# Kernel optimization log

Measured on AMD Instinct MI355X. Metric: run time of the kernel, lower is better.

## Reference

```python
import math
import jax
import jax.numpy as jnp
from jax import lax

D_MODEL = 1024
BATCH = 32
SEQ = 256
DEPTH = 4
DEC_BATCH = 2
DEC_SEQ = 2048

N_MIXERS = 3
N_GLA = (DEPTH + 2) // 3
N_FN = (DEPTH + 1) // 3
N_HY = DEPTH // 3
EPS = 1e-6

GLA_HEADS = 4
GLA_KEY = D_MODEL // 2
GLA_VAL = D_MODEL
GLA_DK = GLA_KEY // GLA_HEADS
GLA_DV = GLA_VAL // GLA_HEADS
GLA_RANK = 16
GLA_GATE_NORM = 16.0
GLA_CHUNK = 32
GLA_IN = 2 * GLA_KEY + 2 * GLA_VAL + 2 * GLA_RANK

FN_WIDTH = D_MODEL
FN_GROUPS = 4
FN_GC = FN_WIDTH // FN_GROUPS

HY_WIDTH = D_MODEL
HY_ORDER = 2
HY_SHORT = 3
HY_EMB = 33
HY_BANDS = (HY_EMB - 1) // 2
HY_FFN = 64
HY_TARGET = 1e-2
HY_MIN_DECAY = math.log(HY_TARGET) / 1.5
HY_MAX_DECAY = math.log(HY_TARGET) / 0.3


F32 = jnp.float32


def rms_norm(x, g):
    xf = x.astype(F32)
    y = xf * lax.rsqrt(jnp.mean(xf * xf, axis=-1, keepdims=True) + EPS)
    return (y * g.astype(F32)).astype(x.dtype)


def gla_scan(q, k, v, logg, s0):
    bsz, L, H, _ = q.shape
    dv = v.shape[-1]
    n = L // GLA_CHUNK

    def chunks(a):
        return a.reshape(bsz, n, GLA_CHUNK, *a.shape[2:]).swapaxes(0, 1)

    tri = jnp.tril(jnp.ones((GLA_CHUNK, GLA_CHUNK), dtype=bool))[None, :, :, None, None]

    def step(s, inp):
        qi, ki, vi, gi = inp
        bcum = jnp.cumsum(gi, axis=1)
        o_inter = jnp.einsum('bchk,bhkv->bchv', qi * jnp.exp(bcum), s)
        diff = bcum[:, :, None] - bcum[:, None, :]
        dec = jnp.where(tri, jnp.exp(jnp.where(tri, diff, 0.0)), 0.0)
        att = jnp.einsum('bqhk,bshk,bqshk->bhqs', qi.astype(F32), ki.astype(F32), dec)
        o_intra = jnp.einsum('bhqs,bshv->bqhv', att, vi.astype(F32))
        blast = bcum[:, -1]
        s_new = jnp.exp(blast)[..., None] * s + jnp.einsum(
            'bshk,bshv->bhkv', ki * jnp.exp(blast[:, None] - bcum), vi.astype(F32))
        return s_new, o_inter + o_intra

    s_fin, o = lax.scan(step, s0.astype(F32), (chunks(q), chunks(k), chunks(v), chunks(logg)))
    return o.swapaxes(0, 1).reshape(bsz, L, H, dv), s_fin


def gla_mixer(h, w_in, w_dec, b_dec, onorm_g, w_out, s0_f, s0_b):
    bsz, L, _ = h.shape
    proj = h @ w_in
    o1 = GLA_KEY
    o2 = 2 * GLA_KEY
    o3 = o2 + GLA_VAL
    o4 = o3 + GLA_VAL
    o5 = o4 + GLA_RANK
    q = (proj[..., :o1] * GLA_DK ** -0.5).reshape(bsz, L, GLA_HEADS, GLA_DK)
    k = proj[..., o1:o2].reshape(bsz, L, GLA_HEADS, GLA_DK)
    v = proj[..., o2:o3].reshape(bsz, L, GLA_HEADS, GLA_DV)
    r = proj[..., o3:o4]

    def log_decay(lr, d):
        logit = (lr @ w_dec[d] + b_dec[d]).astype(F32)
        return (jax.nn.log_sigmoid(logit) / GLA_GATE_NORM).reshape(bsz, L, GLA_HEADS, GLA_DK)

    g_f = log_decay(proj[..., o4:o5], 0)
    g_b = log_decay(proj[..., o5:], 1)
    o_f, s_f = gla_scan(q, k, v, g_f, s0_f)
    o_b, s_b = gla_scan(jnp.flip(q, 1), jnp.flip(k, 1), jnp.flip(v, 1), jnp.flip(g_b, 1), s0_b)
    o = o_f + jnp.flip(o_b, 1)
    o = o * lax.rsqrt(jnp.mean(o * o, axis=-1, keepdims=True) + EPS) * onorm_g.astype(F32)
    o = o.reshape(bsz, L, GLA_VAL) * jax.nn.silu(r.astype(F32))
    return o.astype(h.dtype) @ w_out, s_f, s_b


def fnet_mixer(h, w_in, w_out):
    bsz, L, _ = h.shape
    proj = h @ w_in
    u, z = proj[..., :FN_WIDTH], proj[..., FN_WIDTH:]
    ug = u.astype(F32).reshape(bsz, L, FN_GROUPS, FN_GC)
    f = jnp.fft.fft2(ug, axes=(1, 3), norm='ortho').real.reshape(bsz, L, FN_WIDTH)
    y = f * jax.nn.silu(z.astype(F32))
    return y.astype(h.dtype) @ w_out


def hyena_filters(L, w1, b1, w2, b2, w3, b3, w4, freq):
    t = jnp.linspace(0.0, 1.0, L, dtype=F32)[:, None]
    w = 2.0 * math.pi * jnp.arange(L, dtype=F32)[:, None] / L
    f = jnp.linspace(1e-4, HY_BANDS - 1, HY_BANDS, dtype=F32)[None, :]
    zpos = jnp.concatenate([t, jnp.cos(f * w), -jnp.sin(f * w)], axis=-1)
    fr = freq.astype(F32)
    a = jnp.sin(fr * (zpos @ w1 + b1))
    a = jnp.sin(fr * (a @ w2 + b2))
    a = jnp.sin(fr * (a @ w3 + b3))
    hf = (a @ w4).astype(F32).reshape(L, HY_ORDER, 2, HY_WIDTH)
    deltas = jnp.abs(jnp.linspace(HY_MIN_DECAY, HY_MAX_DECAY, HY_WIDTH, dtype=F32))
    hf = hf * jnp.exp(-t * deltas)[:, None, None, :]
    fwd, bwd = hf[:, :, 0], hf[:, :, 1]
    two_sided = jnp.concatenate(
        [fwd, jnp.zeros((1, HY_ORDER, HY_WIDTH), F32), jnp.flip(bwd[1:], axis=0)], axis=0)
    return jnp.fft.rfft(two_sided, axis=0)


def long_conv(u, filt_f):
    L = u.shape[1]
    U = jnp.fft.rfft(u, n=2 * L, axis=1)
    return jnp.fft.irfft(U * filt_f[None], n=2 * L, axis=1)[:, :L]


def hyena_mixer(h, w_in, conv_w, conv_b, w1, b1, w2, b2, w3, b3, w4, freq, d_skip, w_out):
    L = h.shape[1]
    proj = h @ w_in
    u, z = proj[..., :3 * HY_WIDTH], proj[..., 3 * HY_WIDTH:]
    up = jnp.pad(u, ((0, 0), (1, 1), (0, 0)))
    u = up[:, :-2] * conv_w[0] + up[:, 1:-1] * conv_w[1] + up[:, 2:] * conv_w[2] + conv_b
    x1, x2, v = jnp.split(u.astype(F32), 3, axis=-1)
    filt_f = hyena_filters(L, w1, b1, w2, b2, w3, b3, w4, freq)
    y = v
    for n, gate in enumerate((x1, x2)):
        y = gate * (long_conv(y, filt_f[:, n]) + y * d_skip[n].astype(F32))
    y = y * jax.nn.silu(z.astype(F32))
    return y.astype(h.dtype) @ w_out


def setup_inputs(seed: int = 0) -> dict:
    key = jax.random.key(seed)
    ks = iter(jax.random.split(key, 40))

    def nrm(shape, scale):
        return jax.random.normal(next(ks), shape, F32) * scale

    D = D_MODEL
    return {
        'x_prompt': nrm((BATCH, SEQ, D), 1.0),
        'x_sample': nrm((DEC_BATCH, DEC_SEQ, D), 1.0),
        'state_gla': nrm((DEC_BATCH, N_GLA, 2, GLA_HEADS, GLA_DK, GLA_DV), 1.0),
        'c': nrm((DEC_BATCH, D), 1.0),
        'c_ctx': nrm((D,), 1.0),
        'mod_w': nrm((DEPTH, D, 3 * D), 0.5 * D ** -0.5),
        'mod_b': nrm((DEPTH, 3 * D), 0.01),
        'norm_g': 1.0 + nrm((DEPTH, D), 0.05),
        'final_norm_g': 1.0 + nrm((D,), 0.05),
        'gla_w_in': nrm((N_GLA, D, GLA_IN), D ** -0.5),
        'gla_w_dec': nrm((N_GLA, 2, GLA_RANK, GLA_KEY), GLA_RANK ** -0.5),
        'gla_b_dec': nrm((N_GLA, 2, GLA_KEY), 0.5),
        'gla_onorm_g': 1.0 + nrm((N_GLA, GLA_DV), 0.05),
        'gla_w_out': nrm((N_GLA, GLA_VAL, D), GLA_VAL ** -0.5),
        'fn_w_in': nrm((N_FN, D, 2 * FN_WIDTH), D ** -0.5),
        'fn_w_out': nrm((N_FN, FN_WIDTH, D), FN_WIDTH ** -0.5),
        'hy_w_in': nrm((N_HY, D, 4 * HY_WIDTH), D ** -0.5),
        'hy_conv_w': nrm((N_HY, HY_SHORT, 3 * HY_WIDTH), HY_SHORT ** -0.5),
        'hy_conv_b': nrm((N_HY, 3 * HY_WIDTH), 0.02),
        'hy_ffn_w1': nrm((N_HY, HY_EMB, HY_FFN), HY_EMB ** -0.5),
        'hy_ffn_b1': nrm((N_HY, HY_FFN), 0.1),
        'hy_ffn_w2': nrm((N_HY, HY_FFN, HY_FFN), HY_FFN ** -0.5),
        'hy_ffn_b2': nrm((N_HY, HY_FFN), 0.1),
        'hy_ffn_w3': nrm((N_HY, HY_FFN, HY_FFN), HY_FFN ** -0.5),
        'hy_ffn_b3': nrm((N_HY, HY_FFN), 0.1),
        'hy_ffn_w4': nrm((N_HY, HY_FFN, HY_ORDER * 2 * HY_WIDTH), 0.1 * HY_FFN ** -0.5),
        'hy_freq': 1.0 + nrm((N_HY, HY_FFN), 0.1),
        'hy_d': nrm((N_HY, HY_ORDER, HY_WIDTH), 0.5),
        'hy_w_out': nrm((N_HY, HY_WIDTH, D), HY_WIDTH ** -0.5),
    }


def reference(x_prompt, x_sample, state_gla, c, c_ctx, mod_w, mod_b, norm_g, final_norm_g,
              gla_w_in, gla_w_dec, gla_b_dec, gla_onorm_g, gla_w_out,
              fn_w_in, fn_w_out,
              hy_w_in, hy_conv_w, hy_conv_b, hy_ffn_w1, hy_ffn_b1, hy_ffn_w2, hy_ffn_b2,
              hy_ffn_w3, hy_ffn_b3, hy_ffn_w4, hy_freq, hy_d, hy_w_out):
    ctx_mod = jnp.einsum('d,lde->le', jax.nn.silu(c_ctx), mod_w) + mod_b
    lat_mod = jnp.einsum('bd,lde->lbe', jax.nn.silu(c), mod_w) + mod_b[:, None]
    xp, xs = x_prompt, x_sample
    new_states = []
    for i in range(DEPTH):
        kind, j = i % N_MIXERS, i // N_MIXERS
        sh_c, sc_c, g_c = jnp.split(ctx_mod[i], 3, axis=-1)
        sh_s, sc_s, g_s = jnp.split(lat_mod[i][:, None, :], 3, axis=-1)
        hp = rms_norm(xp, norm_g[i]) * (1.0 + sc_c) + sh_c
        hs = rms_norm(xs, norm_g[i]) * (1.0 + sc_s) + sh_s
        if kind == 0:
            zero = jnp.zeros((xp.shape[0], GLA_HEADS, GLA_DK, GLA_DV), F32)
            prm = (gla_w_in[j], gla_w_dec[j], gla_b_dec[j], gla_onorm_g[j], gla_w_out[j])
            op, s_f, s_b = gla_mixer(hp, *prm, zero, zero)
            os_, _, _ = gla_mixer(hs, *prm, state_gla[:, j, 0], state_gla[:, j, 1])
            new_states.append(jnp.stack([s_f, s_b], axis=1))
        elif kind == 1:
            op = fnet_mixer(hp, fn_w_in[j], fn_w_out[j])
            os_ = fnet_mixer(hs, fn_w_in[j], fn_w_out[j])
        else:
            prm = (hy_w_in[j], hy_conv_w[j], hy_conv_b[j], hy_ffn_w1[j], hy_ffn_b1[j],
                   hy_ffn_w2[j], hy_ffn_b2[j], hy_ffn_w3[j], hy_ffn_b3[j], hy_ffn_w4[j],
                   hy_freq[j], hy_d[j], hy_w_out[j])
            op = hyena_mixer(hp, *prm)
            os_ = hyena_mixer(hs, *prm)
        xp = xp + g_c * op
        xs = xs + g_s * os_
    y_prompt = rms_norm(xp, final_norm_g)
    y_sample = rms_norm(xs, final_norm_g)
    new_state_gla = jnp.stack(new_states, axis=1).astype(x_prompt.dtype)
    return (y_prompt, y_sample, new_state_gla)
```

## Files before the change

### kernel.hip

```cpp
#include <hip/hip_runtime.h>
#include <hip/hip_cooperative_groups.h>
#include <cstdio>
namespace cg = cooperative_groups;

typedef unsigned short bf16_t;
typedef short bf16x8 __attribute__((ext_vector_type(8)));
typedef float f32x16 __attribute__((ext_vector_type(16)));

#ifndef PROBE
#define PROBE 0
#endif
#define NTOK 12288
#define NCTX 8192
#define DM 1024
#define LCTX 256
#define LLAT 2048
#define NTHR 256
#define SMEM_BYTES 73728
#define LDSS 72
#define TWO_PI 6.283185307179586f

struct Params {
  const float *x_prompt, *x_sample, *state_gla, *c, *c_ctx, *mod_w, *mod_b, *norm_g, *final_norm_g;
  const float *gla_w_in, *gla_w_dec, *gla_b_dec, *gla_onorm_g, *gla_w_out;
  const float *fn_w_in, *fn_w_out;
  const float *hy_w_in, *hy_conv_w, *hy_conv_b, *hy_w1, *hy_b1, *hy_w2, *hy_b2, *hy_w3, *hy_b3, *hy_w4, *hy_freq, *hy_d, *hy_w_out;
  float* out;
  bf16_t* h;
  bf16_t* big;
  float* modv;
  bf16_t* wt_gla_in0; bf16_t* wt_gla_in1; bf16_t* wt_gla_out0; bf16_t* wt_gla_out1;
  bf16_t* wt_fn_in; bf16_t* wt_fn_out; bf16_t* wt_hy_in; bf16_t* wt_hy_out;
  bf16_t* tabA; bf16_t* tabB_ctx; bf16_t* tabB_lat;
  bf16_t* filt_ctx; bf16_t* filt_lat;
  float* filt_a3;
  unsigned* bar;
  int use_cg; int pad;
};

typedef __bf16 bf16n2 __attribute__((ext_vector_type(2)));
typedef float f32n2 __attribute__((ext_vector_type(2)));
__device__ __forceinline__ unsigned pk2(float a, float b) {
  f32n2 v = {a, b};
  return __builtin_bit_cast(unsigned, __builtin_convertvector(v, bf16n2));
}
__device__ __forceinline__ bf16_t f2bf(float x) { return (bf16_t)(pk2(x, 0.f) & 0xffffu); }
__device__ __forceinline__ float bf2f(bf16_t b) { return __uint_as_float(((unsigned)b) << 16); }
__device__ __forceinline__ float siluf(float x) { return x / (1.f + expf(-x)); }
__device__ __forceinline__ float logsigf(float x) { return fminf(x, 0.f) - log1pf(expf(-fabsf(x))); }
__device__ __forceinline__ int opaque_tid() { int t = threadIdx.x; asm volatile("" : "+v"(t)); return t; }
__device__ __forceinline__ int opq(int t) { asm volatile("" : "+v"(t)); return t; }
__device__ __forceinline__ int opaque_bid() { int b = blockIdx.x; asm volatile("" : "+s"(b)); return b; }
__device__ __forceinline__ int first_item_(int bid, int off) {
  int G = gridDim.x;
  return (int)((bid + G - (off % G)) % G);
}
#define first_item(off) first_item_(bid, off)

#define GEMM_BUF (2 * 128 * LDSS)
__device__ __forceinline__ void gemm_tile(const bf16_t* __restrict__ A, long lda, const bf16_t* __restrict__ B, long ldb,
                                          int K, bf16_t* sbase, f32x16 (&acc)[2][2], const int tid) {
  const int lane = tid & 63, wave = tid >> 6;
  const int wm = wave >> 1, wn = wave & 1;
  const int lr = tid >> 3, lc = (tid & 7) * 8;
#pragma unroll
  for (int i = 0; i < 2; ++i)
#pragma unroll
    for (int j = 0; j < 2; ++j)
#pragma unroll
      for (int r = 0; r < 16; ++r) acc[i][j][r] = 0.f;
  const bf16_t* pa = A + (long)lr * lda + lc;
  const bf16_t* pb = B + (long)lr * ldb + lc;
  uint4 xa0, xa1, xa2, xa3, xb0, xb1, xb2, xb3;
  uint4 ya0, ya1, ya2, ya3, yb0, yb1, yb2, yb3;
#define GEMM_GLOAD(S, ko)                                  \
  S##a0 = *(const uint4*)(pa + (ko));                      \
  S##a1 = *(const uint4*)(pa + 32 * lda + (ko));           \
  S##a2 = *(const uint4*)(pa + 64 * lda + (ko));           \
  S##a3 = *(const uint4*)(pa + 96 * lda + (ko));           \
  S##b0 = *(const uint4*)(pb + (ko));                      \
  S##b1 = *(const uint4*)(pb + 32 * ldb + (ko));           \
  S##b2 = *(const uint4*)(pb + 64 * ldb + (ko));           \
  S##b3 = *(const uint4*)(pb + 96 * ldb + (ko));
#define GEMM_LSTORE(S, buf)                                                                      \
  { bf16_t* wa = sbase + (buf) * GEMM_BUF + lr * LDSS + lc; bf16_t* wb = wa + 128 * LDSS;         \
    *(uint4*)(wa) = S##a0; *(uint4*)(wa + 32 * LDSS) = S##a1; *(uint4*)(wa + 64 * LDSS) = S##a2; *(uint4*)(wa + 96 * LDSS) = S##a3; \
    *(uint4*)(wb) = S##b0; *(uint4*)(wb + 32 * LDSS) = S##b1; *(uint4*)(wb + 64 * LDSS) = S##b2; *(uint4*)(wb + 96 * LDSS) = S##b3; }
#define GEMM_COMPUTE(buf)                                                                         \
  { __builtin_amdgcn_s_setprio(1); const bf16_t* ra = sbase + (buf) * GEMM_BUF + (wm * 64 + (lane & 31)) * LDSS + (lane >> 5) * 8; \
    const bf16_t* rb = sbase + (buf) * GEMM_BUF + 128 * LDSS + (wn * 64 + (lane & 31)) * LDSS + (lane >> 5) * 8; \
    _Pragma("unroll") for (int kk = 0; kk < 4; ++kk) {                                            \
      const bf16x8 af0 = *(const bf16x8*)(ra + kk * 16), af1 = *(const bf16x8*)(ra + 32 * LDSS + kk * 16); \
      const bf16x8 bf0 = *(const bf16x8*)(rb + kk * 16), bf1 = *(const bf16x8*)(rb + 32 * LDSS + kk * 16); \
      acc[0][0] = __builtin_amdgcn_mfma_f32_32x32x16_bf16(af0, bf0, acc[0][0], 0, 0, 0);         \
      acc[0][1] = __builtin_amdgcn_mfma_f32_32x32x16_bf16(af0, bf1, acc[0][1], 0, 0, 0);         \
      acc[1][0] = __builtin_amdgcn_mfma_f32_32x32x16_bf16(af1, bf0, acc[1][0], 0, 0, 0);         \
      acc[1][1] = __builtin_amdgcn_mfma_f32_32x32x16_bf16(af1, bf1, acc[1][1], 0, 0, 0);         \
    } __builtin_amdgcn_s_setprio(0); }
  const int nk = K >> 6;
  GEMM_GLOAD(x, 0)
  if (nk > 1) { GEMM_GLOAD(y, 64) }
  __syncthreads();
  GEMM_LSTORE(x, 0)
  if (nk > 2) { GEMM_GLOAD(x, 128) }
  __syncthreads();
  for (int kt = 0; kt < nk; kt += 2) {
    GEMM_COMPUTE(0)
    if (kt + 1 < nk) { GEMM_LSTORE(y, 1) }
    if (kt + 3 < nk) { GEMM_GLOAD(y, (kt + 3) * 64) }
    __syncthreads();
    if (kt + 1 < nk) {
      GEMM_COMPUTE(1)
      if (kt + 2 < nk) { GEMM_LSTORE(x, 0) }
      if (kt + 4 < nk) { GEMM_GLOAD(x, (kt + 4) * 64) }
      __syncthreads();
    }
  }
}

__device__ __forceinline__ void gemm_tile_h(const bf16_t* __restrict__ A, long lda, const bf16_t* __restrict__ B, long ldb,
                                            int K, bf16_t* sbase, f32x16 (&acc)[2], const int tid) {
  const int lane = tid & 63, wave = tid >> 6;
  const int wm = wave >> 1, wn = wave & 1;
  const int lr = tid >> 3, lc = (tid & 7) * 8;
#pragma unroll
  for (int i = 0; i < 2; ++i)
#pragma unroll
    for (int r = 0; r < 16; ++r) acc[i][r] = 0.f;
  const bf16_t* pa = A + (long)lr * lda + lc;
  const bf16_t* pb = B + (long)lr * ldb + lc;
  uint4 xa0, xa1, xa2, xa3, xb0, xb1;
  uint4 ya0, ya1, ya2, ya3, yb0, yb1;
#define GEMMH_GLOAD(S, ko)                                 \
  S##a0 = *(const uint4*)(pa + (ko));                      \
  S##a1 = *(const uint4*)(pa + 32 * lda + (ko));           \
  S##a2 = *(const uint4*)(pa + 64 * lda + (ko));           \
  S##a3 = *(const uint4*)(pa + 96 * lda + (ko));           \
  S##b0 = *(const uint4*)(pb + (ko));                      \
  S##b1 = *(const uint4*)(pb + 32 * ldb + (ko));
#define GEMMH_LSTORE(S, buf)                                                                     \
  { bf16_t* wa = sbase + (buf) * GEMM_BUF + lr * LDSS + lc; bf16_t* wb = wa + 128 * LDSS;         \
    *(uint4*)(wa) = S##a0; *(uint4*)(wa + 32 * LDSS) = S##a1; *(uint4*)(wa + 64 * LDSS) = S##a2; *(uint4*)(wa + 96 * LDSS) = S##a3; \
    *(uint4*)(wb) = S##b0; *(uint4*)(wb + 32 * LDSS) = S##b1; }
#define GEMMH_COMPUTE(buf)                                                                        \
  { const bf16_t* ra = sbase + (buf) * GEMM_BUF + (wm * 64 + (lane & 31)) * LDSS + (lane >> 5) * 8; \
    const bf16_t* rb = sbase + (buf) * GEMM_BUF + 128 * LDSS + (wn * 32 + (lane & 31)) * LDSS + (lane >> 5) * 8; \
    _Pragma("unroll") for (int kk = 0; kk < 4; ++kk) {                                            \
      const bf16x8 af0 = *(const bf16x8*)(ra + kk * 16), af1 = *(const bf16x8*)(ra + 32 * LDSS + kk * 16); \
      const bf16x8 bf0 = *(const bf16x8*)(rb + kk * 16);                                          \
      acc[0] = __builtin_amdgcn_mfma_f32_32x32x16_bf16(af0, bf0, acc[0], 0, 0, 0);               \
      acc[1] = __builtin_amdgcn_mfma_f32_32x32x16_bf16(af1, bf0, acc[1], 0, 0, 0);               \
    } }
  const int nk = K >> 6;
  GEMMH_GLOAD(x, 0)
  if (nk > 1) { GEMMH_GLOAD(y, 64) }
  __syncthreads();
  GEMMH_LSTORE(x, 0)
  if (nk > 2) { GEMMH_GLOAD(x, 128) }
  __syncthreads();
  for (int kt = 0; kt < nk; kt += 2) {
    if (kt + 1 < nk) { GEMMH_LSTORE(y, 1) }
    if (kt + 3 < nk) { GEMMH_GLOAD(y, (kt + 3) * 64) }
    GEMMH_COMPUTE(0)
    __syncthreads();
    if (kt + 1 < nk) {
      if (kt + 2 < nk) { GEMMH_LSTORE(x, 0) }
      if (kt + 4 < nk) { GEMMH_GLOAD(x, (kt + 4) * 64) }
      GEMMH_COMPUTE(1)
      __syncthreads();
    }
  }
}

#define EPI_BEGIN_(ROWEXPR)                                                        \
  {                                                                                \
    const int e_lane = tid & 63, e_wave = tid >> 6;                                \
    const int e_wm = e_wave >> 1, e_wn = e_wave & 1;                               \
    _Pragma("unroll") for (int e_i = 0; e_i < 2; ++e_i)                            \
    _Pragma("unroll") for (int e_j = 0; e_j < 2; ++e_j)                            \
    _Pragma("unroll") for (int e_r = 0; e_r < 16; ++e_r) {                         \
      const int row = ROWEXPR;                                                     \
      const int col = e_wn * 64 + e_j * 32 + (e_lane & 31);                        \
      const float val = acc[e_i][e_j][e_r];
#define EPI_BEGIN EPI_BEGIN_(e_wm * 64 + e_i * 32 + 8 * (e_r >> 2) + 4 * (e_lane >> 5) + (e_r & 3))
#define EPI_BEGIN_OPQ EPI_BEGIN_(opq(e_wm * 64 + e_i * 32 + 8 * (e_r >> 2) + 4 * (e_lane >> 5)) + (e_r & 3))
#define EPI_END }}
#define EPIS_BEGIN                                                                 \
  {                                                                                \
    const int e_lane = tid & 63, e_wave = tid >> 6;                                \
    const int e_rowl = (e_wave >> 1) * 64 + 4 * (e_lane >> 5);                     \
    const int e_coll = (e_wave & 1) * 64 + (e_lane & 31);                          \
    _Pragma("unroll") for (int e_i = 0; e_i < 2; ++e_i)                            \
    _Pragma("unroll") for (int e_j = 0; e_j < 2; ++e_j)                            \
    _Pragma("unroll") for (int e_r = 0; e_r < 16; ++e_r) {                         \
      const int e_rowu = e_i * 32 + 8 * (e_r >> 2) + (e_r & 3);                    \
      const int e_colu = e_j * 32;                                                 \
      const float val = acc[e_i][e_j][e_r];
// ... 234 lines not shown
  wt_transpose_items(p.gla_w_out, p.wt_gla_out0, 1024, 1024, 288, smem);
  wt_transpose_items(p.fn_w_in, p.wt_fn_in, 2048, 2048, 32, smem);
  wt_transpose_items(p.fn_w_out, p.wt_fn_out, 1024, 1024, 32, smem);
  wt_transpose_items(p.hy_w_in, p.wt_hy_in, 4096, 4096, 288, smem);
  wt_transpose_items(p.hy_w_out, p.wt_hy_out, 1024, 1024, 288, smem);
  wt_transpose_items(p.gla_w_in + (long)1024 * 3104, p.wt_gla_in1, 3104, 3200, 32, smem);
  wt_transpose_items(p.gla_w_out + (long)1024 * 1024, p.wt_gla_out1, 1024, 1024, 288, smem);
}

static __device__ __forceinline__ void phase_norm(const Params& p, int layer) {
  const int tid = opaque_tid(); const int bid = opaque_bid(); (void)tid; (void)bid;
  const int lane = tid & 63, wave = tid >> 6;
  const float* g = p.norm_g + layer * 1024;
  const int stride = gridDim.x * 4;
  for (int t0 = bid * 4 + wave; t0 < NTOK; t0 += 2 * stride) {
    float4 v[2][4];
#pragma unroll
    for (int u = 0; u < 2; ++u) {
      const int t = t0 + u * stride;
      if (t < NTOK) {
        const float* xr;
        if (layer == 0) xr = (t < NCTX) ? (p.x_prompt + (long)t * 1024) : (p.x_sample + (long)(t - NCTX) * 1024);
        else xr = p.out + (long)t * 1024;
#pragma unroll
        for (int i = 0; i < 4; ++i) v[u][i] = *(const float4*)(xr + lane * 4 + 256 * i);
      }
    }
#pragma unroll
    for (int u = 0; u < 2; ++u) {
      const int t = t0 + u * stride;
      if (t < NTOK) {
        const float* mv = p.modv + (layer * 3 + tok_which(t)) * 3072;
        float ss = 0.f;
#pragma unroll
        for (int i = 0; i < 4; ++i) ss += v[u][i].x * v[u][i].x + v[u][i].y * v[u][i].y + v[u][i].z * v[u][i].z + v[u][i].w * v[u][i].w;
#pragma unroll
        for (int o = 32; o > 0; o >>= 1) ss += __shfl_xor(ss, o);
        const float rstd = rsqrtf(ss * (1.0f / 1024.0f) + 1e-6f);
#pragma unroll
        for (int i = 0; i < 4; ++i) {
          const int c0 = lane * 4 + 256 * i;
          const float4 gg = *(const float4*)(g + c0);
          const float4 sh = *(const float4*)(mv + c0);
          const float4 sc = *(const float4*)(mv + 1024 + c0);
          uint2 w;
          w.x = pk2((v[u][i].x * rstd * gg.x) * (1.f + sc.x) + sh.x, (v[u][i].y * rstd * gg.y) * (1.f + sc.y) + sh.y);
          w.y = pk2((v[u][i].z * rstd * gg.z) * (1.f + sc.z) + sh.z, (v[u][i].w * rstd * gg.w) * (1.f + sc.w) + sh.w);
          *(uint2*)(p.h + (long)t * 1024 + c0) = w;
        }
      }
    }
  }
}

static __device__ __forceinline__ void phase_final_norm(const Params& p) {
  const int tid = opaque_tid(); const int bid = opaque_bid(); (void)tid; (void)bid;
  const int lane = tid & 63, wave = tid >> 6;
  for (int t = bid * 4 + wave; t < NTOK; t += gridDim.x * 4) {
    float* xr = p.out + (long)t * 1024;
    float4 v[4];
    float ss = 0.f;
#pragma unroll
    for (int i = 0; i < 4; ++i) {
      v[i] = *(const float4*)(xr + lane * 4 + 256 * i);
      ss += v[i].x * v[i].x + v[i].y * v[i].y + v[i].z * v[i].z + v[i].w * v[i].w;
    }
#pragma unroll
    for (int o = 32; o > 0; o >>= 1) ss += __shfl_xor(ss, o);
    const float rstd = rsqrtf(ss * (1.0f / 1024.0f) + 1e-6f);
#pragma unroll
    for (int i = 0; i < 4; ++i) {
      const int c0 = lane * 4 + 256 * i;
      float4 gg = *(const float4*)(p.final_norm_g + c0);
      float4 o;
      o.x = v[i].x * rstd * gg.x; o.y = v[i].y * rstd * gg.y; o.z = v[i].z * rstd * gg.z; o.w = v[i].w * rstd * gg.w;
      *(float4*)(xr + c0) = o;
    }
  }
}

static __device__ __forceinline__ void phase_gemm_out(const Params& p, int layer, const bf16_t* Wt, char* smem, const int dummy) {
  const int tid = opaque_tid(); const int bid = opaque_bid(); (void)tid; (void)bid;
  bf16_t* sA = (bf16_t*)smem;
  float* outp = dummy ? (float*)p.big : p.out;
  const int n_tiles = 96 * 8;
  const int nfull = (gridDim.x == 512) ? 512 : n_tiles;
  const int n_items = nfull + 2 * (n_tiles - nfull);
  for (int item = bid; item < n_items; item += gridDim.x) {
    const bool is_half = item >= nfull;
    const int tile = is_half ? nfull + ((item - nfull) >> 1) : item;
    const int hsel = is_half ? ((item - nfull) & 1) : 0;
    const int mt = tile % 96, nt = tile / 96;
    const int m0 = mt * 128, n0 = nt * 128 + hsel * 64;
    const float* gate = p.modv + (layer * 3 + tok_which(m0)) * 3072 + 2048;
    const float* xsrc = (layer == 0) ? ((m0 < NCTX) ? p.x_prompt : (p.x_sample - (long)NCTX * 1024)) : p.out;
    const int e_lane = tid & 63, e_wave = tid >> 6;
    const int e_wm = e_wave >> 1, e_wn = e_wave & 1;
    if (!is_half) {
      f32x16 acc[2][2];
      gemm_tile(p.h + (long)m0 * 1024, 1024, Wt + (long)n0 * 1024, 1024, 1024, sA, acc, tid);
      float xo[2][2][16];
      const float* xb = xsrc + (long)m0 * 1024 + n0;
      float* ob = outp + (long)m0 * 1024 + n0;
      EPIS_BEGIN
        (void)val;
        const unsigned lo = 4u * (unsigned)(e_rowl * 1024 + e_coll);
        xo[e_i][e_j][e_r] = *(const float*)((const char*)(xb + e_rowu * 1024 + e_colu) + lo);
      EPI_END
      EPIS_BEGIN
        const unsigned lo = 4u * (unsigned)(e_rowl * 1024 + e_coll);
        *(float*)((char*)(ob + e_rowu * 1024 + e_colu) + lo) = xo[e_i][e_j][e_r] + gate[n0 + e_coll + e_colu] * val;
      EPI_END
    } else {
      f32x16 acc[2];
      gemm_tile_h(p.h + (long)m0 * 1024, 1024, Wt + (long)n0 * 1024, 1024, 1024, sA, acc, tid);
      const int n = n0 + e_wn * 32 + (e_lane & 31);
      const float gn = gate[n];
      float xo[2][16];
#pragma unroll
      for (int e_i = 0; e_i < 2; ++e_i)
#pragma unroll
        for (int e_r = 0; e_r < 16; ++e_r) {
          const int row = e_wm * 64 + e_i * 32 + 8 * (e_r >> 2) + 4 * (e_lane >> 5) + (e_r & 3);
          xo[e_i][e_r] = xsrc[(long)(m0 + row) * 1024 + n];
        }
#pragma unroll
      for (int e_i = 0; e_i < 2; ++e_i)
#pragma unroll
        for (int e_r = 0; e_r < 16; ++e_r) {
          const int row = e_wm * 64 + e_i * 32 + 8 * (e_r >> 2) + 4 * (e_lane >> 5) + (e_r & 3);
          outp[(long)(m0 + row) * 1024 + n] = xo[e_i][e_r] + gn * acc[e_i][e_r];
        }
    }
  }
}

#define GLA_PROJ(p) ((p).big)
#define GLA_LR(p) ((float*)((p).big + (long)NTOK * 3072))
#define GLA_OF(p) ((p).big + (long)NTOK * 3072 + (long)NTOK * 64)
#define GLA_OB(p) (GLA_OF(p) + (long)NTOK * 1024)

static __device__ __forceinline__ void phase_gla_in(const Params& p, const bf16_t* Wt, char* smem) {
  const int tid = opaque_tid(); const int bid = opaque_bid(); (void)tid; (void)bid;
  bf16_t* sA = (bf16_t*)smem;
  bf16_t* proj = GLA_PROJ(p);
  float* lrb = GLA_LR(p);
  const int n_tiles = 96 * 25;
  for (int tile = bid; tile < n_tiles; tile += gridDim.x) {
    const int mt = tile % 96, nt = tile / 96;
    const int m0 = mt * 128, n0 = nt * 128;
    f32x16 acc[2][2];
    gemm_tile(p.h + (long)m0 * 1024, 1024, Wt + (long)n0 * 1024, 1024, 1024, sA, acc, tid);
    if (n0 < 3072) {
      bf16_t* tb = proj + (long)m0 * 3072 + n0;
      EPIS_BEGIN
        const unsigned lo = 2u * (unsigned)(e_rowl * 3072 + e_coll);
        *(bf16_t*)((char*)(tb + e_rowu * 3072 + e_colu) + lo) = f2bf(val);
      EPI_END
    } else {
      EPI_BEGIN
        const int t = m0 + row, n = n0 + col;
        if (n < 3104) lrb[(long)t * 32 + (n - 3072)] = val;
      EPI_END
    }
  }
}

#define GLA_IMG1(p) (GLA_OB(p) + (long)NTOK * 1024)
#define GLA_BLAST(p) ((float*)(GLA_IMG1(p) + (long)NTOK * 1024))
static __device__ __forceinline__ void phase_gla_prep(const Params& p, int j, char* smem, const int dummy) {
  const int tid = opaque_tid(); const int bid = opaque_bid();
  float* sLR = (float*)smem;
  bf16_t* proj = GLA_PROJ(p);
  bf16_t* img1 = GLA_IMG1(p);
  const float* lrb = GLA_LR(p);
  float* blast = GLA_BLAST(p);
  const int dkl = tid & 127, dir = tid >> 7;
  for (int it = bid; it < (NTOK / 32) * 4; it += gridDim.x) {
    const int tb = it >> 2, hh = it & 3;
    const int dk = hh * 128 + dkl;
    __syncthreads();
    ((float4*)sLR)[tid] = *(const float4*)(lrb + ((long)tb * 32 + (tid >> 3)) * 32 + (tid & 7) * 4);
    unsigned rqk[32];
    {
      const bf16_t* rp = proj + ((long)tb * 32 + (dir ? 31 : 0)) * 3072 + dk;
      const long rstep = dir ? -3072 : 3072;
#pragma unroll
      for (int s_ = 0; s_ < 32; ++s_) {
        rqk[s_] = (unsigned)rp[0] | ((unsigned)rp[512] << 16);
        rp += rstep;
      }
    }
    float wd[16];
    const float* wdp = p.gla_w_dec + ((long)(j * 2 + dir) * 16) * 512 + dk;
#pragma unroll
    for (int r = 0; r < 16; ++r) wd[r] = wdp[r * 512];
    const float bd = p.gla_b_dec[(j * 2 + dir) * 512 + dk];
    __syncthreads();
    float* sC = sLR + 1024 + tid;
    float run = 0.f;
#pragma unroll
    for (int s_ = 0; s_ < 32; ++s_) {
      const int pos = dir ? 31 - s_ : s_;
      const float4* lp = (const float4*)(sLR + pos * 32 + dir * 16);
      float lg = bd;
#pragma unroll
      for (int r4 = 0; r4 < 4; ++r4) {
        const float4 l4 = lp[r4];
        lg += l4.x * wd[r4 * 4 + 0] + l4.y * wd[r4 * 4 + 1] + l4.z * wd[r4 * 4 + 2] + l4.w * wd[r4 * 4 + 3];
      }
      run += (fminf(lg, 0.f) - __logf(1.f + __expf(-fabsf(lg)))) * (1.0f / 16.0f);
      sC[s_ * 256] = run;
    }
    blast[((long)dir * (NTOK / 32) + tb) * 512 + dk] = run;
    bf16_t* dst = dir ? img1 : (dummy ? GLA_OF(p) : proj);
    const long dstr = (dir || dummy) ? 1024 : 3072;
#pragma unroll
    for (int s_ = 0; s_ < 32; ++s_) {
      const int pos = dir ? 31 - s_ : s_;
      const long tok = (long)tb * 32 + pos;
      const float e0 = sC[s_ * 256] - run;
      const float qs = 0.08838834764831845f * __expf(fminf(e0, 80.f));
      const float ks = __expf(-e0);
      const unsigned o2 = pk2(bf2f((bf16_t)(rqk[s_] & 0xffffu)) * qs, bf2f((bf16_t)(rqk[s_] >> 16)) * ks);
      dst[tok * dstr + dk] = (bf16_t)(o2 & 0xffffu);
      dst[tok * dstr + 512 + dk] = (bf16_t)(o2 >> 16);
    }
  }
}

#define QS 136
#define TS 40
#define GLA_SLOC(p) ((float*)((p).h))
#define GLA_GSEG(p) (((float*)((p).h)) + (long)128 * 128 * 256)
__device__ __forceinline__ int crow_(int r, int hf) { return (r & 3) + 8 * (r >> 2) + 4 * hf; }
// ... 187 lines not shown
    gla_load(0, RA);
    gla_load(1, RB);
    __syncthreads();
    for (int c = 0; c < 8; c += 2) {
      gla_chunk(c, RA);
      gla_chunk(c + 1, RB);
    }
    const int rbo = opq((kh * 64 + 4 * hf) * 256 + vcol);
    if (!lat) {
      float* so = p.out + (long)NTOK * 1024 + ((((long)b * 2 + j) * 2 + dir) * 4 + hh) * 128 * 256 + rbo;
#pragma unroll
      for (int r = 0; r < 16; ++r) {
        so[crow_(r, 0) * 256] = S0[r];
        so[(32 + crow_(r, 0)) * 256] = S1[r];
      }
    } else if (pass == 0) {
      const int ci = (((b * 8 + sidx) * 4 + hh) * 2 + dir);
      float* sl = sloc + (long)ci * 128 * 256 + rbo;
#pragma unroll
      for (int r = 0; r < 16; ++r) {
        sl[crow_(r, 0) * 256] = S0[r];
        sl[(32 + crow_(r, 0)) * 256] = S1[r];
      }
      if (vt == 0 && tid < 128) gseg[ci * 128 + tid] = gsum;
    }
    __syncthreads();
  }
}

static __device__ __forceinline__ void phase_gla_combine(const Params& p, int j) {
  const int tid = opaque_tid(); const int bid = opaque_bid(); (void)tid; (void)bid;
  const int lane = tid & 63, wave = tid >> 6;
  const bf16_t* proj = GLA_PROJ(p);
  const bf16_t* of = GLA_OF(p);
  const bf16_t* ob = GLA_OB(p);
  const float* og = p.gla_onorm_g + j * 256;
  const float4 gg = *(const float4*)(og + lane * 4);
  const int stride = gridDim.x * 4;
  for (int it0 = bid * 4 + wave; it0 < NTOK * 4; it0 += 4 * stride) {
    uint2 a[4], b[4], r[4];
#pragma unroll
    for (int u = 0; u < 4; ++u) {
      const int it = it0 + u * stride;
      if (it < NTOK * 4) {
        const int t = it >> 2, hh = it & 3;
        const long base = (long)t * 1024 + hh * 256 + lane * 4;
        a[u] = *(const uint2*)(of + base);
        b[u] = *(const uint2*)(ob + base);
        r[u] = *(const uint2*)(proj + (long)t * 3072 + 2048 + hh * 256 + lane * 4);
      }
    }
#pragma unroll
    for (int u = 0; u < 4; ++u) {
      const int it = it0 + u * stride;
      if (it < NTOK * 4) {
        const int t = it >> 2, hh = it & 3;
        const long base = (long)t * 1024 + hh * 256 + lane * 4;
        float o[4];
        o[0] = bf2f(a[u].x & 0xffff) + bf2f(b[u].x & 0xffff);
        o[1] = bf2f(a[u].x >> 16) + bf2f(b[u].x >> 16);
        o[2] = bf2f(a[u].y & 0xffff) + bf2f(b[u].y & 0xffff);
        o[3] = bf2f(a[u].y >> 16) + bf2f(b[u].y >> 16);
        const float r0 = bf2f(r[u].x & 0xffff), r1 = bf2f(r[u].x >> 16), r2 = bf2f(r[u].y & 0xffff), r3 = bf2f(r[u].y >> 16);
        float ss = o[0] * o[0] + o[1] * o[1] + o[2] * o[2] + o[3] * o[3];
#pragma unroll
        for (int sft = 32; sft > 0; sft >>= 1) ss += __shfl_xor(ss, sft);
        const float rstd = rsqrtf(ss * (1.0f / 256.0f) + 1e-6f);
        uint2 w;
        w.x = pk2(o[0] * rstd * gg.x * siluf(r0), o[1] * rstd * gg.y * siluf(r1));
        w.y = pk2(o[2] * rstd * gg.z * siluf(r2), o[3] * rstd * gg.w * siluf(r3));
        *(uint2*)(p.h + base) = w;
      }
    }
  }
}

#define FN_PROJ(p) ((p).big)
#define FN_XCS_CTX(p) ((p).big + (long)NTOK * 2048)
#define FN_XCS_LAT(p) (FN_XCS_CTX(p) + (long)NCTX * 2048)

static __device__ __forceinline__ void phase_fn_in(const Params& p, char* smem) {
  const int tid = opaque_tid(); const int bid = opaque_bid(); (void)tid; (void)bid;
  bf16_t* sA = (bf16_t*)smem;
  bf16_t* proj = FN_PROJ(p);
  const int n_tiles = 96 * 16;
  for (int tile = bid; tile < n_tiles; tile += gridDim.x) {
    const int mt = tile % 96, nt = tile / 96;
    const int m0 = mt * 128, n0 = nt * 128;
    f32x16 acc[2][2];
    gemm_tile(p.h + (long)m0 * 1024, 1024, p.wt_fn_in + (long)n0 * 1024, 1024, 1024, sA, acc, tid);
    {
      bf16_t* tb = proj + (long)m0 * 2048 + n0;
      EPIS_BEGIN
        const unsigned lo = 2u * (unsigned)(e_rowl * 2048 + e_coll);
        *(bf16_t*)((char*)(tb + e_rowu * 2048 + e_colu) + lo) = f2bf(val);
      EPI_END
    }
  }
}

static __device__ __forceinline__ void phase_fn_a(const Params& p, char* smem) {
  const int tid = opaque_tid(); const int bid = opaque_bid(); (void)tid; (void)bid;
  bf16_t* sA = (bf16_t*)smem;
  const bf16_t* proj = FN_PROJ(p);
  const int n_tiles = 4 * 96 * 4;
  for (int tile = bid; tile < n_tiles; tile += gridDim.x) {
    const int mt = tile & 3, g = (tile >> 2) & 3, tt = tile >> 4;
    const int m0 = mt * 128, t0 = tt * 128;
    f32x16 acc[2][2];
    gemm_tile(p.tabA + (long)m0 * 256, 256, proj + (long)t0 * 2048 + g * 256, 2048, 256, sA, acc, tid);
    const bool lat = t0 >= NCTX;
    const int L = lat ? LLAT : LCTX;
    const int b = lat ? ((t0 - NCTX) >> 11) : (t0 >> 8);
    const int pos0 = lat ? ((t0 - NCTX) & 2047) : (t0 & 255);
    bf16_t* dst = lat ? FN_XCS_LAT(p) : FN_XCS_CTX(p);
    {
      const int cs = m0 >> 8, co0 = m0 & 255;
      const int ld2 = 2 * L;
      bf16_t* tb = dst + ((long)((b * 4 + g) * 256 + co0)) * ld2 + cs * L + pos0;
      EPIS_BEGIN
        const unsigned lo = 2u * (unsigned)(e_rowl * ld2 + e_coll);
        *(bf16_t*)((char*)(tb + e_rowu * ld2 + e_colu) + lo) = f2bf(val);
      EPI_END
    }
  }
}

static __device__ __forceinline__ void phase_fn_b(const Params& p, char* smem) {
  const int tid = opaque_tid(); const int bid = opaque_bid(); (void)tid; (void)bid;
  bf16_t* sA = (bf16_t*)smem;
  const bf16_t* proj = FN_PROJ(p);
  const int n_lat = 2 * 4 * 16 * 2;
  const int n_ctx = 32 * 4 * 2 * 2;
  const bool rebal = (gridDim.x == 512);
  for (int it_ = bid; it_ < (rebal ? 1024 : n_lat + n_ctx); it_ += gridDim.x) {
    int tile = it_;
    if (rebal) {
      if (it_ < 512) tile = (it_ < 256) ? it_ : (256 + 2 * (it_ - 256));
      else tile = (it_ - 512 < 256) ? -1 : (256 + 2 * (it_ - 768) + 1);
      if (tile < 0) continue;
    }
    int b, g, mt, nt, L, tbase;
    const bf16_t *tab, *xcs;
    if (tile < n_lat) {
      nt = tile & 1; mt = (tile >> 1) & 15; g = (tile >> 5) & 3; b = tile >> 7;
      L = LLAT; tbase = NCTX + b * LLAT; tab = p.tabB_lat; xcs = FN_XCS_LAT(p);
    } else {
      int t2 = tile - n_lat;
      nt = t2 & 1; mt = (t2 >> 1) & 1; g = (t2 >> 2) & 3; b = t2 >> 4;
      L = LCTX; tbase = b * LCTX; tab = p.tabB_ctx; xcs = FN_XCS_CTX(p);
    }
    const int m0 = mt * 128, n0 = nt * 128;
    f32x16 acc[2][2];
    gemm_tile(tab + (long)m0 * (2 * L), 2 * L, xcs + ((long)((b * 4 + g) * 256 + n0)) * (2 * L), 2 * L, 2 * L, sA, acc, tid);
    const float scale = rsqrtf((float)L * 256.0f);
    {
      const int e_lane = tid & 63, e_wave = tid >> 6;
      const int e_wm = e_wave >> 1, e_wn = e_wave & 1;
#pragma unroll
      for (int e_i = 0; e_i < 2; ++e_i)
#pragma unroll
        for (int e_j = 0; e_j < 2; ++e_j) {
          const int rowb = opq(e_wm * 64 + e_i * 32 + 4 * (e_lane >> 5));
          const int ch = g * 256 + n0 + e_wn * 64 + e_j * 32 + (e_lane & 31);
          bf16_t zr[16];
#pragma unroll
          for (int e_r = 0; e_r < 16; ++e_r) zr[e_r] = proj[(long)(tbase + m0 + rowb + 8 * (e_r >> 2) + (e_r & 3)) * 2048 + 1024 + ch];
#pragma unroll
          for (int e_r = 0; e_r < 16; ++e_r)
            p.h[(long)(tbase + m0 + rowb + 8 * (e_r >> 2) + (e_r & 3)) * 1024 + ch] = f2bf(acc[e_i][e_j][e_r] * scale * siluf(bf2f(zr[e_r])));
        }
    }
  }
}

#define HY_UT(p) ((p).big)
#define HY_YT(p) ((p).big + (long)4096 * NTOK)

static __device__ __forceinline__ void phase_hy_in(const Params& p, char* smem) {
  const int tid = opaque_tid(); const int bid = opaque_bid(); (void)tid; (void)bid;
  bf16_t* sA = (bf16_t*)smem;
  bf16_t* uT = HY_UT(p);
  const int n_tiles = 32 * 96;
  for (int tile = bid; tile < n_tiles; tile += gridDim.x) {
    const int nt = tile % 96, mt = tile / 96;
    const int m0 = mt * 128, n0 = nt * 128;
    f32x16 acc[2][2];
    gemm_tile(p.wt_hy_in + (long)m0 * 1024, 1024, p.h + (long)n0 * 1024, 1024, 1024, sA, acc, tid);
    {
      bf16_t* tb = uT + (long)m0 * NTOK + n0;
      EPIS_BEGIN
        const unsigned lo = 2u * (unsigned)(e_rowl * NTOK + e_coll);
        *(bf16_t*)((char*)(tb + e_rowu * NTOK + e_colu) + lo) = f2bf(val);
      EPI_END
    }
  }
}

__device__ __forceinline__ int upad(int pos) { return pos + 8 * (pos >> 5); }
static __device__ __forceinline__ void phase_hy_conv(const Params& p, char* smem) {
  const int tid = opaque_tid(); const int bid = opaque_bid();
  bf16_t* sU = (bf16_t*)smem;
  bf16_t* sX1 = sU + 10240;
  bf16_t* sX2 = sX1 + 8192;
  bf16_t* sR0 = sX2 + 8192;
  bf16_t* sR1 = sR0 + 4128;
  const bf16_t* uT = HY_UT(p);
  bf16_t* yT = HY_YT(p);
  const int lane = tid & 63, wave = tid >> 6, l31 = lane & 31, hf = lane >> 5;
  const int n_items = 1024 + 1024;
  for (int it = bid; it < n_items; it += gridDim.x) {
    const bool lat = it < 1024;
    const int ch = lat ? it : (it - 1024);
    const int L = lat ? LLAT : LCTX;
    const int nb = L >> 5;
    const int tok0 = lat ? NCTX : 0;
    const int ntw = lat ? 1 : 2;
    const bf16_t* filt = (lat ? p.filt_lat : p.filt_ctx);
    __syncthreads();
    for (int pc = 0; pc < ntw; ++pc) {
      const int p0 = pc * 4096 + tid * 16;
      const bool has_l = (p0 & (L - 1)) != 0, has_r = ((p0 + 16) & (L - 1)) != 0;
#pragma unroll
      for (int g = 0; g < 3; ++g) {
        const int f = g * 1024 + ch;
        const bf16_t* row = uT + (long)f * NTOK + tok0 + p0;
        const uint4 v0 = *(const uint4*)row, v1 = *(const uint4*)(row + 8);
        float e[18];
        e[0] = has_l ? bf2f(row[-1]) : 0.f;
        e[17] = has_r ? bf2f(row[16]) : 0.f;
        const unsigned vv[8] = {v0.x, v0.y, v0.z, v0.w, v1.x, v1.y, v1.z, v1.w};
#pragma unroll
        for (int q = 0; q < 8; ++q) { e[1 + 2 * q] = bf2f((bf16_t)(vv[q] & 0xffffu)); e[2 + 2 * q] = bf2f((bf16_t)(vv[q] >> 16)); }
        const float w0 = p.hy_conv_w[f], w1 = p.hy_conv_w[3072 + f], w2 = p.hy_conv_w[6144 + f], bb = p.hy_conv_b[f];
        unsigned o[8];
#pragma unroll
        for (int q = 0; q < 8; ++q) {
          const float a0 = e[2 * q] * w0 + e[2 * q + 1] * w1 + e[2 * q + 2] * w2 + bb;
          const float a1 = e[2 * q + 1] * w0 + e[2 * q + 2] * w1 + e[2 * q + 3] * w2 + bb;
          o[q] = pk2(a0, a1);
        }
        bf16_t* dst = (g == 0) ? (sX1 + p0) : (g == 1) ? (sX2 + p0) : (sU + upad(p0));
        uint4 o0, o1;
        o0.x = o[0]; o0.y = o[1]; o0.z = o[2]; o0.w = o[3];
        o1.x = o[4]; o1.y = o[5]; o1.z = o[6]; o1.w = o[7];
        *(uint4*)dst = o0;
        *(uint4*)(dst + 8) = o1;
      }
    }
    const int xa = (L - 1) - l31 + 8 * hf;
    const bf16_t* Rp = (xa & 1) ? (sR1 - 1) : sR0;
    float y1r[2][16];
    for (int order = 0; order < 2; ++order) {
      const bf16_t* fsrc = filt + ((long)(order * 1024 + ch)) * (2 * L);
      for (int x8 = tid; x8 < (2 * L) / 8; x8 += NTHR) {
        const uint4 v = *(const uint4*)(fsrc + 8 * x8);
        *(uint4*)(sR0 + 8 * x8) = v;
        const unsigned vv[4] = {v.x, v.y, v.z, v.w};
#pragma unroll
        for (int q = 0; q < 4; ++q) {
          if (8 * x8 + 2 * q >= 1) sR1[8 * x8 + 2 * q - 1] = (bf16_t)(vv[q] & 0xffffu);
          sR1[8 * x8 + 2 * q] = (bf16_t)(vv[q] >> 16);
        }
      }
      __syncthreads();
      const float dsk = p.hy_d[order * 1024 + ch];
      const bf16_t* gate = order ? sX2 : sX1;
#pragma unroll
      for (int tt = 0; tt < 2; ++tt) {
        if (tt < ntw) {
          int bt, i_blk, dlo, dhi;
// ... 253 lines not shown
```

Measured before the change: 1.548 ms.

## Prefetch next GEMM tile's first K-slices during current tile's tail

The GEMM tile routine now keeps its staging registers in the caller, so the last iterations of one tile's K loop can issue global loads for the first two K-slices of the block's next tile in the persistent loop. The GLA input, FNet input and Hyena input GEMM phases pass the next tile's pointers, and the next call skips its initial loads when they are already preloaded. This is meant to hide the global-load latency at the start of each tile. The cost is more live registers across the epilogue, which could lower occupancy or cause spills. Separately, the FNet phase-A epilogue is changed from the strided EPIS store macro to a simpler per-element indexed store.

```diff
diff --git a/kernel.hip b/kernel.hip
--- a/kernel.hip
+++ b/kernel.hip
@@ -58,8 +58,12 @@
 #define first_item(off) first_item_(bid, off)
 
 #define GEMM_BUF (2 * 128 * LDSS)
+#define GEMM_STAGE_DECL uint4 g_xa0, g_xa1, g_xa2, g_xa3, g_xb0, g_xb1, g_xb2, g_xb3, g_ya0, g_ya1, g_ya2, g_ya3, g_yb0, g_yb1, g_yb2, g_yb3;
+#define GEMM_STAGE_ARGS g_xa0, g_xa1, g_xa2, g_xa3, g_xb0, g_xb1, g_xb2, g_xb3, g_ya0, g_ya1, g_ya2, g_ya3, g_yb0, g_yb1, g_yb2, g_yb3
 __device__ __forceinline__ void gemm_tile(const bf16_t* __restrict__ A, long lda, const bf16_t* __restrict__ B, long ldb,
-                                          int K, bf16_t* sbase, f32x16 (&acc)[2][2], const int tid) {
+                                          int K, bf16_t* sbase, f32x16 (&acc)[2][2], const int tid,
+                                          uint4& xa0, uint4& xa1, uint4& xa2, uint4& xa3, uint4& xb0, uint4& xb1, uint4& xb2, uint4& xb3, uint4& ya0, uint4& ya1, uint4& ya2, uint4& ya3, uint4& yb0, uint4& yb1, uint4& yb2, uint4& yb3,
+                                          const bool preloaded, const bf16_t* An, const bf16_t* Bn) {
   const int lane = tid & 63, wave = tid >> 6;
   const int wm = wave >> 1, wn = wave & 1;
   const int lr = tid >> 3, lc = (tid & 7) * 8;
@@ -71,17 +75,19 @@
       for (int r = 0; r < 16; ++r) acc[i][j][r] = 0.f;
   const bf16_t* pa = A + (long)lr * lda + lc;
   const bf16_t* pb = B + (long)lr * ldb + lc;
-  uint4 xa0, xa1, xa2, xa3, xb0, xb1, xb2, xb3;
-  uint4 ya0, ya1, ya2, ya3, yb0, yb1, yb2, yb3;
-#define GEMM_GLOAD(S, ko)                                  \
-  S##a0 = *(const uint4*)(pa + (ko));                      \
-  S##a1 = *(const uint4*)(pa + 32 * lda + (ko));           \
-  S##a2 = *(const uint4*)(pa + 64 * lda + (ko));           \
-  S##a3 = *(const uint4*)(pa + 96 * lda + (ko));           \
-  S##b0 = *(const uint4*)(pb + (ko));                      \
-  S##b1 = *(const uint4*)(pb + 32 * ldb + (ko));           \
-  S##b2 = *(const uint4*)(pb + 64 * ldb + (ko));           \
-  S##b3 = *(const uint4*)(pb + 96 * ldb + (ko));
+  const bf16_t* pan = An + (long)lr * lda + lc;
+  const bf16_t* pbn = Bn + (long)lr * ldb + lc;
+#define GEMM_GLOAD_(S, PA, PB, ko)                            \
+  S##a0 = *(const uint4*)(PA + (ko));                      \
+  S##a1 = *(const uint4*)(PA + 32 * lda + (ko));           \
+  S##a2 = *(const uint4*)(PA + 64 * lda + (ko));           \
+  S##a3 = *(const uint4*)(PA + 96 * lda + (ko));           \
+  S##b0 = *(const uint4*)(PB + (ko));                      \
+  S##b1 = *(const uint4*)(PB + 32 * ldb + (ko));           \
+  S##b2 = *(const uint4*)(PB + 64 * ldb + (ko));           \
+  S##b3 = *(const uint4*)(PB + 96 * ldb + (ko));
+#define GEMM_GLOAD(S, ko) GEMM_GLOAD_(S, pa, pb, ko)
+#define GEMM_GLOADN(S, ko) GEMM_GLOAD_(S, pan, pbn, ko)
 #define GEMM_LSTORE(S, buf)                                                                      \
   { bf16_t* wa = sbase + (buf) * GEMM_BUF + lr * LDSS + lc; bf16_t* wb = wa + 128 * LDSS;         \
     *(uint4*)(wa) = S##a0; *(uint4*)(wa + 32 * LDSS) = S##a1; *(uint4*)(wa + 64 * LDSS) = S##a2; *(uint4*)(wa + 96 * LDSS) = S##a3; \
@@ -98,8 +104,11 @@
       acc[1][1] = __builtin_amdgcn_mfma_f32_32x32x16_bf16(af1, bf1, acc[1][1], 0, 0, 0);         \
     } __builtin_amdgcn_s_setprio(0); }
   const int nk = K >> 6;
-  GEMM_GLOAD(x, 0)
-  if (nk > 1) { GEMM_GLOAD(y, 64) }
+  const bool hasn = (An != nullptr);
+  if (!preloaded) {
+    GEMM_GLOAD(x, 0)
+    if (nk > 1) { GEMM_GLOAD(y, 64) }
+  }
   __syncthreads();
   GEMM_LSTORE(x, 0)
   if (nk > 2) { GEMM_GLOAD(x, 128) }
@@ -108,11 +117,13 @@
     GEMM_COMPUTE(0)
     if (kt + 1 < nk) { GEMM_LSTORE(y, 1) }
     if (kt + 3 < nk) { GEMM_GLOAD(y, (kt + 3) * 64) }
+    else if (hasn && kt + 3 == nk + 1) { GEMM_GLOADN(y, 64) }
     __syncthreads();
     if (kt + 1 < nk) {
       GEMM_COMPUTE(1)
       if (kt + 2 < nk) { GEMM_LSTORE(x, 0) }
       if (kt + 4 < nk) { GEMM_GLOAD(x, (kt + 4) * 64) }
+      else if (hasn && kt + 4 == nk) { GEMM_GLOADN(x, 0) }
       __syncthreads();
     }
   }
@@ -513,6 +524,7 @@
 static __device__ __forceinline__ void phase_gemm_out(const Params& p, int layer, const bf16_t* Wt, char* smem, const int dummy) {
   const int tid = opaque_tid(); const int bid = opaque_bid(); (void)tid; (void)bid;
   bf16_t* sA = (bf16_t*)smem;
+  GEMM_STAGE_DECL
   float* outp = dummy ? (float*)p.big : p.out;
   const int n_tiles = 96 * 8;
   const int nfull = (gridDim.x == 512) ? 512 : n_tiles;
@@ -529,7 +541,7 @@
     const int e_wm = e_wave >> 1, e_wn = e_wave & 1;
     if (!is_half) {
       f32x16 acc[2][2];
-      gemm_tile(p.h + (long)m0 * 1024, 1024, Wt + (long)n0 * 1024, 1024, 1024, sA, acc, tid);
+      gemm_tile(p.h + (long)m0 * 1024, 1024, Wt + (long)n0 * 1024, 1024, 1024, sA, acc, tid, GEMM_STAGE_ARGS, false, nullptr, nullptr);
       float xo[2][2][16];
       const float* xb = xsrc + (long)m0 * 1024 + n0;
       float* ob = outp + (long)m0 * 1024 + n0;
@@ -574,6 +586,8 @@
 static __device__ __forceinline__ void phase_gla_in(const Params& p, const bf16_t* Wt, char* smem) {
   const int tid = opaque_tid(); const int bid = opaque_bid(); (void)tid; (void)bid;
   bf16_t* sA = (bf16_t*)smem;
+  GEMM_STAGE_DECL
+  bool pre = false;
   bf16_t* proj = GLA_PROJ(p);
   float* lrb = GLA_LR(p);
   const int n_tiles = 96 * 25;
@@ -581,7 +595,13 @@
     const int mt = tile % 96, nt = tile / 96;
     const int m0 = mt * 128, n0 = nt * 128;
     f32x16 acc[2][2];
-    gemm_tile(p.h + (long)m0 * 1024, 1024, Wt + (long)n0 * 1024, 1024, 1024, sA, acc, tid);
+    {
+      const int tn = tile + gridDim.x;
+      const bool hn = tn < n_tiles;
+      gemm_tile(p.h + (long)m0 * 1024, 1024, Wt + (long)n0 * 1024, 1024, 1024, sA, acc, tid, GEMM_STAGE_ARGS, pre,
+                hn ? p.h + (long)((tn % 96) * 128) * 1024 : nullptr, hn ? Wt + (long)((tn / 96) * 128) * 1024 : nullptr);
+      pre = hn;
+    }
     if (n0 < 3072) {
       bf16_t* tb = proj + (long)m0 * 3072 + n0;
       EPIS_BEGIN
@@ -935,13 +955,21 @@
 static __device__ __forceinline__ void phase_fn_in(const Params& p, char* smem) {
   const int tid = opaque_tid(); const int bid = opaque_bid(); (void)tid; (void)bid;
   bf16_t* sA = (bf16_t*)smem;
+  GEMM_STAGE_DECL
+  bool pre = false;
   bf16_t* proj = FN_PROJ(p);
   const int n_tiles = 96 * 16;
   for (int tile = bid; tile < n_tiles; tile += gridDim.x) {
     const int mt = tile % 96, nt = tile / 96;
     const int m0 = mt * 128, n0 = nt * 128;
     f32x16 acc[2][2];
-    gemm_tile(p.h + (long)m0 * 1024, 1024, p.wt_fn_in + (long)n0 * 1024, 1024, 1024, sA, acc, tid);
+    {
+      const int tn = tile + gridDim.x;
+      const bool hn = tn < n_tiles;
+      gemm_tile(p.h + (long)m0 * 1024, 1024, p.wt_fn_in + (long)n0 * 1024, 1024, 1024, sA, acc, tid, GEMM_STAGE_ARGS, pre,
+                hn ? p.h + (long)((tn % 96) * 128) * 1024 : nullptr, hn ? p.wt_fn_in + (long)((tn / 96) * 128) * 1024 : nullptr);
+      pre = hn;
+    }
     {
       bf16_t* tb = proj + (long)m0 * 2048 + n0;
       EPIS_BEGIN
@@ -955,33 +983,31 @@
 static __device__ __forceinline__ void phase_fn_a(const Params& p, char* smem) {
   const int tid = opaque_tid(); const int bid = opaque_bid(); (void)tid; (void)bid;
   bf16_t* sA = (bf16_t*)smem;
+  GEMM_STAGE_DECL
   const bf16_t* proj = FN_PROJ(p);
   const int n_tiles = 4 * 96 * 4;
   for (int tile = bid; tile < n_tiles; tile += gridDim.x) {
     const int mt = tile & 3, g = (tile >> 2) & 3, tt = tile >> 4;
     const int m0 = mt * 128, t0 = tt * 128;
     f32x16 acc[2][2];
-    gemm_tile(p.tabA + (long)m0 * 256, 256, proj + (long)t0 * 2048 + g * 256, 2048, 256, sA, acc, tid);
+    gemm_tile(p.tabA + (long)m0 * 256, 256, proj + (long)t0 * 2048 + g * 256, 2048, 256, sA, acc, tid, GEMM_STAGE_ARGS, false, nullptr, nullptr);
     const bool lat = t0 >= NCTX;
     const int L = lat ? LLAT : LCTX;
     const int b = lat ? ((t0 - NCTX) >> 11) : (t0 >> 8);
     const int pos0 = lat ? ((t0 - NCTX) & 2047) : (t0 & 255);
     bf16_t* dst = lat ? FN_XCS_LAT(p) : FN_XCS_CTX(p);
-    {
-      const int cs = m0 >> 8, co0 = m0 & 255;
-      const int ld2 = 2 * L;
-      bf16_t* tb = dst + ((long)((b * 4 + g) * 256 + co0)) * ld2 + cs * L + pos0;
-      EPIS_BEGIN
-        const unsigned lo = 2u * (unsigned)(e_rowl * ld2 + e_coll);
-        *(bf16_t*)((char*)(tb + e_rowu * ld2 + e_colu) + lo) = f2bf(val);
-      EPI_END
-    }
+    EPI_BEGIN_OPQ
+      const int m = m0 + row;
+      const int cs = m >> 8, co = m & 255;
+      dst[((long)((b * 4 + g) * 256 + co)) * (2 * L) + cs * L + pos0 + col] = f2bf(val);
+    EPI_END
   }
 }
 
 static __device__ __forceinline__ void phase_fn_b(const Params& p, char* smem) {
   const int tid = opaque_tid(); const int bid = opaque_bid(); (void)tid; (void)bid;
   bf16_t* sA = (bf16_t*)smem;
+  GEMM_STAGE_DECL
   const bf16_t* proj = FN_PROJ(p);
   const int n_lat = 2 * 4 * 16 * 2;
   const int n_ctx = 32 * 4 * 2 * 2;
@@ -1005,7 +1031,7 @@
     }
     const int m0 = mt * 128, n0 = nt * 128;
     f32x16 acc[2][2];
-    gemm_tile(tab + (long)m0 * (2 * L), 2 * L, xcs + ((long)((b * 4 + g) * 256 + n0)) * (2 * L), 2 * L, 2 * L, sA, acc, tid);
+    gemm_tile(tab + (long)m0 * (2 * L), 2 * L, xcs + ((long)((b * 4 + g) * 256 + n0)) * (2 * L), 2 * L, 2 * L, sA, acc, tid, GEMM_STAGE_ARGS, false, nullptr, nullptr);
     const float scale = rsqrtf((float)L * 256.0f);
     {
       const int e_lane = tid & 63, e_wave = tid >> 6;
@@ -1033,13 +1059,21 @@
 static __device__ __forceinline__ void phase_hy_in(const Params& p, char* smem) {
   const int tid = opaque_tid(); const int bid = opaque_bid(); (void)tid; (void)bid;
   bf16_t* sA = (bf16_t*)smem;
+  GEMM_STAGE_DECL
+  bool pre = false;
   bf16_t* uT = HY_UT(p);
   const int n_tiles = 32 * 96;
   for (int tile = bid; tile < n_tiles; tile += gridDim.x) {
     const int nt = tile % 96, mt = tile / 96;
     const int m0 = mt * 128, n0 = nt * 128;
     f32x16 acc[2][2];
-    gemm_tile(p.wt_hy_in + (long)m0 * 1024, 1024, p.h + (long)n0 * 1024, 1024, 1024, sA, acc, tid);
+    {
+      const int tn = tile + gridDim.x;
+      const bool hn = tn < n_tiles;
+      gemm_tile(p.wt_hy_in + (long)m0 * 1024, 1024, p.h + (long)n0 * 1024, 1024, 1024, sA, acc, tid, GEMM_STAGE_ARGS, pre,
+                hn ? p.wt_hy_in + (long)((tn / 96) * 128) * 1024 : nullptr, hn ? p.h + (long)((tn % 96) * 128) * 1024 : nullptr);
+      pre = hn;
+    }
     {
       bf16_t* tb = uT + (long)m0 * NTOK + n0;
       EPIS_BEGIN
```

After: 1.543 ms. Within noise of the previous version (-0.3%).
